# Kernel tuning notes

Hardware: AMD Instinct MI355X
Metric: run time of the kernel (lower is better)

Reference implementation:

```python
import math
import jax, jax.numpy as jnp
from jax import lax

D_MODEL = 1024
BATCH = 8
SEQ = 2048
DEPTH = 4


f32 = jnp.float32

GRID_W = 64
CTX_LEN = 256
D_MIX = D_MODEL
POOL_WIDTH = D_MIX // 4
POOL_WINDOWS = (2, 4, 8, 16)
POOL_GROUP = POOL_WIDTH // len(POOL_WINDOWS)
SSM_WIDTH = D_MIX // 4
SSM_GROUP_CH = 16
SSM_GROUPS = SSM_WIDTH // SSM_GROUP_CH
SSM_STATE = 64
ATTN_WIDTH = D_MIX - POOL_WIDTH - SSM_WIDTH
HEAD_DIM = 64
N_HEADS = ATTN_WIDTH // HEAD_DIM
N_KV_HEADS = 2
GROUP = N_HEADS // N_KV_HEADS
KV_WIDTH = N_KV_HEADS * HEAD_DIM
WINDOW = 128
BLOCK = 128
ROPE_BASE = 10000.0
ROPE_FREQS = HEAD_DIM // 4
IN_SPLITS = (POOL_WIDTH, POOL_WIDTH + SSM_WIDTH, POOL_WIDTH + SSM_WIDTH + ATTN_WIDTH,
             POOL_WIDTH + SSM_WIDTH + ATTN_WIDTH + KV_WIDTH)
IN_WIDTH = POOL_WIDTH + SSM_WIDTH + ATTN_WIDTH + 2 * KV_WIDTH
D_FF = -(-8 * D_MODEL // (3 * 256)) * 256
N_MOD = 6
EPS = 1e-6


def _rms(x, g):
    x32 = x.astype(f32)
    y = x32 * lax.rsqrt(jnp.mean(x32 * x32, axis=-1, keepdims=True) + EPS)
    return y * g.astype(f32)


def _rmsnorm(x, g):
    return _rms(x, g).astype(x.dtype)


def _axial_rope_tables(L):
    rows = L // GRID_W
    pos = jnp.arange(L)
    row = jnp.repeat(jnp.arange(rows), GRID_W, total_repeat_length=L).astype(f32)
    col = (pos % GRID_W).astype(f32)
    inv = jnp.power(ROPE_BASE, -jnp.arange(ROPE_FREQS, dtype=f32) / ROPE_FREQS)
    ang = jnp.stack([row[:, None] * inv, col[:, None] * inv], axis=1)
    return jnp.cos(ang), jnp.sin(ang)


def _apply_axial_rope(x, cos, sin):
    xs = x.reshape(x.shape[:-1] + (2, 2, ROPE_FREQS))
    x1, x2 = xs[..., 0, :], xs[..., 1, :]
    c = cos[None, :, None]
    s = sin[None, :, None]
    return jnp.stack([x1 * c - x2 * s, x2 * c + x1 * s], axis=-2).reshape(x.shape)


def _pool_mixer(u, pool_w, pool_scale):
    B, L, _ = u.shape
    u32 = u.astype(f32)
    cs = jnp.pad(jnp.cumsum(u32, axis=1), ((0, 0), (1, 0), (0, 0)))
    us = u32.reshape(B, L, len(POOL_WINDOWS), POOL_GROUP)
    css = cs.reshape(B, L + 1, len(POOL_WINDOWS), POOL_GROUP)
    t = jnp.arange(L)
    diffs = []
    for gi, w in enumerate(POOL_WINDOWS):
        lo = jnp.clip(t - w // 2, 0, L)
        hi = jnp.clip(t + w // 2, 0, L)
        csg = css[:, :, gi]
        mean = (csg[:, hi] - csg[:, lo]) / (hi - lo).astype(f32)[None, :, None]
        diffs.append(mean - us[:, :, gi])
    d = jnp.stack(diffs, axis=2)
    y = jnp.einsum('blgc,gcd->blgd', d, pool_w.astype(f32)).reshape(B, L, POOL_WIDTH)
    return (y * pool_scale.astype(f32)).astype(u.dtype)


def _scan_op(left, right):
    a_l, b_l = left
    a_r, b_r = right
    return a_l * a_r, a_r * b_l + b_r


def _linear_scan(a_bar, bu, s0):
    if s0 is not None:
        bu = bu.at[:, 0].add(a_bar * s0)
    a_full = jnp.broadcast_to(a_bar, bu.shape)
    _, s = lax.associative_scan(_scan_op, (a_full, bu), axis=1)
    return s


def _ssm_discretize(a_re, a_im, log_dt, b_re, b_im):
    lam = lax.complex(jnp.minimum(a_re.astype(f32), -1e-4), a_im.astype(f32))
    dt = jnp.exp(log_dt.astype(f32))[:, None]
    a_bar = jnp.exp(lam * dt)
    b = lax.complex(b_re.astype(f32), b_im.astype(f32))
    b_bar = ((a_bar - 1.0) / lam)[..., None] * b
    return a_bar, b_bar


def _ssm_mixer(u_x, u_c, a_re, a_im, log_dt, b_re, b_im, c_re, c_im, d_skip, glu_w, glu_b, need_ctx):
    B, L, _ = u_x.shape
    Lc = u_c.shape[1]
    ux = u_x.astype(f32).reshape(B, L, SSM_GROUPS, SSM_GROUP_CH)
    uc = u_c.astype(f32).reshape(B, Lc, SSM_GROUPS, SSM_GROUP_CH)
    dg = d_skip.astype(f32).reshape(SSM_GROUPS, SSM_GROUP_CH)
    y_x = dg * ux
    y_c = dg * uc if need_ctx else None
    for direction in (0, 1):
        a_bar, b_bar = _ssm_discretize(a_re[direction], a_im[direction], log_dt[direction],
                                       b_re[direction], b_im[direction])
        cmat = lax.complex(c_re[direction].astype(f32), c_im[direction].astype(f32))
        bu_c = jnp.einsum('gpc,blgc->blgp', b_bar, uc)
        bu_x = jnp.einsum('gpc,blgc->blgp', b_bar, ux)
        if direction == 1:
            bu_c = jnp.flip(bu_c, axis=1)
            bu_x = jnp.flip(bu_x, axis=1)
        s_c = _linear_scan(a_bar, bu_c, None)
        s_x = _linear_scan(a_bar, bu_x, s_c[:, -1])
        if direction == 1:
            s_c = jnp.flip(s_c, axis=1)
            s_x = jnp.flip(s_x, axis=1)
        y_x = y_x + jnp.real(jnp.einsum('gcp,blgp->blgc', cmat, s_x))
        if need_ctx:
            y_c = y_c + jnp.real(jnp.einsum('gcp,blgp->blgc', cmat, s_c))

    def glu(y):
        y = jax.nn.gelu(y.reshape(y.shape[0], y.shape[1], SSM_WIDTH))
        return y * jax.nn.sigmoid(y @ glu_w.astype(f32) + glu_b.astype(f32))

    out_x = glu(y_x).astype(u_x.dtype)
    out_c = glu(y_c).astype(u_c.dtype) if need_ctx else None
    return out_x, out_c


def _attn_mixer(q_x, k_x, v_x, q_c, k_c, v_c, q_norm, k_norm, sink, cos, sin, need_ctx):
    B, L, _ = q_x.shape
    Lc = k_c.shape[1]
    nb = L // BLOCK
    scale = HEAD_DIM ** -0.5
    q = _apply_axial_rope(_rms(q_x.reshape(B, L, N_HEADS, HEAD_DIM), q_norm), cos, sin)
    k = _apply_axial_rope(_rms(k_x.reshape(B, L, N_KV_HEADS, HEAD_DIM), k_norm), cos, sin)
    v = v_x.reshape(B, L, N_KV_HEADS, HEAD_DIM)
    kc = _rms(k_c.reshape(B, Lc, N_KV_HEADS, HEAD_DIM), k_norm)
    vc = v_c.reshape(B, Lc, N_KV_HEADS, HEAD_DIM)
    sink_g = sink.astype(f32).reshape(N_KV_HEADS, GROUP)

    qb = q.reshape(B, nb, BLOCK, N_KV_HEADS, GROUP, HEAD_DIM)

    def band(t):
        tp = jnp.pad(t, ((0, 0), (BLOCK, BLOCK), (0, 0), (0, 0)))
        tp = tp.reshape(B, nb + 2, BLOCK, N_KV_HEADS, HEAD_DIM)
        return jnp.concatenate([tp[:, :-2], tp[:, 1:-1], tp[:, 2:]], axis=2)

    kb, vb = band(k), band(v)
    s_win = jnp.einsum('bnqhgd,bnkhd->bnhgqk', qb, kb) * scale
    blk = jnp.arange(nb)[:, None, None]
    q_pos = blk * BLOCK + jnp.arange(BLOCK)[None, :, None]
    k_pos = (blk - 1) * BLOCK + jnp.arange(3 * BLOCK)[None, None, :]
    valid = (jnp.abs(k_pos - q_pos) <= WINDOW) & (k_pos >= 0) & (k_pos < L)
    s_win = jnp.where(valid[None, :, None, None], s_win, -jnp.inf)
    s_ctx = jnp.einsum('bnqhgd,bchd->bnhgqc', qb, kc) * scale
    s_sink = jnp.broadcast_to(sink_g[None, None, :, :, None, None], s_win.shape[:-1] + (1,))
    p = jax.nn.softmax(jnp.concatenate([s_win, s_ctx, s_sink], axis=-1), axis=-1)
    o = (jnp.einsum('bnhgqk,bnkhd->bnqhgd', p[..., :3 * BLOCK], vb.astype(f32))
         + jnp.einsum('bnhgqc,bchd->bnqhgd', p[..., 3 * BLOCK:3 * BLOCK + Lc], vc.astype(f32)))
    out_x = o.reshape(B, L, ATTN_WIDTH).astype(q_x.dtype)

    out_c = None
    if need_ctx:
        qc = _rms(q_c.reshape(B, Lc, N_HEADS, HEAD_DIM), q_norm).reshape(B, Lc, N_KV_HEADS, GROUP, HEAD_DIM)
        sc = jnp.einsum('bqhgd,bkhd->bhgqk', qc, kc) * scale
        sc_sink = jnp.broadcast_to(sink_g[None, :, :, None, None], sc.shape[:-1] + (1,))
        pc = jax.nn.softmax(jnp.concatenate([sc, sc_sink], axis=-1), axis=-1)
        oc = jnp.einsum('bhgqk,bkhd->bqhgd', pc[..., :Lc], vc.astype(f32))
        out_c = oc.reshape(B, Lc, ATTN_WIDTH).astype(q_c.dtype)
    return out_x, out_c


def _mixing(hx, hc, w_in, w_out, pool_w, pool_scale, a_re, a_im, log_dt, b_re, b_im, c_re, c_im,
            d_skip, glu_w, glu_b, q_norm, k_norm, sink, cos, sin, need_ctx):
    pool_x, ssm_x, q_x, k_x, v_x = jnp.split(hx @ w_in, IN_SPLITS, axis=-1)
    pool_c, ssm_c, q_c, k_c, v_c = jnp.split(hc @ w_in, IN_SPLITS, axis=-1)
    po_x = _pool_mixer(pool_x, pool_w, pool_scale)
    so_x, so_c = _ssm_mixer(ssm_x, ssm_c, a_re, a_im, log_dt, b_re, b_im, c_re, c_im,
                            d_skip, glu_w, glu_b, need_ctx)
    ao_x, ao_c = _attn_mixer(q_x, k_x, v_x, q_c, k_c, v_c, q_norm, k_norm, sink, cos, sin, need_ctx)
    out_x = jnp.concatenate([po_x, so_x, ao_x], axis=-1) @ w_out
    out_c = None
    if need_ctx:
        po_c = _pool_mixer(pool_c, pool_w, pool_scale)
        out_c = jnp.concatenate([po_c, so_c, ao_c], axis=-1) @ w_out
    return out_x, out_c


def _swiglu(h, w_gate, w_up, w_down):
    return (jax.nn.silu(h @ w_gate) * (h @ w_up)) @ w_down


def setup_inputs(seed: int = 0) -> dict:
    key = jax.random.key(seed)
    ks = jax.random.split(key, 32)
    nrm = jax.random.normal
    D = D_MODEL
    a_im0 = math.pi * jnp.arange(SSM_STATE, dtype=f32)
    return {
        "x": nrm(ks[0], (BATCH, SEQ, D), f32),
        "c": nrm(ks[1], (BATCH, D), f32),
        "ctx": nrm(ks[2], (BATCH, CTX_LEN, D), f32),
        "c_ctx": nrm(ks[3], (D,), f32),
        "w_mod": nrm(ks[4], (DEPTH, D, N_MOD * D), f32) * (0.5 * D ** -0.5),
        "b_mod": nrm(ks[5], (DEPTH, N_MOD * D), f32) * 0.02,
        "norm_mix": 1.0 + 0.02 * nrm(ks[6], (DEPTH, D), f32),
        "norm_ffn": 1.0 + 0.02 * nrm(ks[7], (DEPTH, D), f32),
        "w_in": nrm(ks[8], (DEPTH, D, IN_WIDTH), f32) * D ** -0.5,
        "w_out": nrm(ks[9], (DEPTH, D_MIX, D), f32) * D_MIX ** -0.5,
        "pool_w": nrm(ks[10], (DEPTH, len(POOL_WINDOWS), POOL_GROUP, POOL_GROUP), f32) * POOL_GROUP ** -0.5,
        "pool_scale": 1.0 + 0.1 * nrm(ks[11], (DEPTH, POOL_WIDTH), f32),
        "ssm_a_re": -0.5 + 0.01 * nrm(ks[12], (DEPTH, 2, SSM_GROUPS, SSM_STATE), f32),
        "ssm_a_im": a_im0 + 0.01 * nrm(ks[13], (DEPTH, 2, SSM_GROUPS, SSM_STATE), f32),
        "ssm_log_dt": jax.random.uniform(ks[14], (DEPTH, 2, SSM_GROUPS), f32,
                                         math.log(1e-3), math.log(1e-1)),
        "ssm_b_re": nrm(ks[15], (DEPTH, 2, SSM_GROUPS, SSM_STATE, SSM_GROUP_CH), f32) * (0.5 / SSM_GROUP_CH) ** 0.5,
        "ssm_b_im": nrm(ks[16], (DEPTH, 2, SSM_GROUPS, SSM_STATE, SSM_GROUP_CH), f32) * (0.5 / SSM_GROUP_CH) ** 0.5,
        "ssm_c_re": nrm(ks[17], (DEPTH, 2, SSM_GROUPS, SSM_GROUP_CH, SSM_STATE), f32) * (0.5 / SSM_STATE) ** 0.5,
        "ssm_c_im": nrm(ks[18], (DEPTH, 2, SSM_GROUPS, SSM_GROUP_CH, SSM_STATE), f32) * (0.5 / SSM_STATE) ** 0.5,
        "ssm_d": nrm(ks[19], (DEPTH, SSM_WIDTH), f32),
        "ssm_glu_w": nrm(ks[20], (DEPTH, SSM_WIDTH, SSM_WIDTH), f32) * SSM_WIDTH ** -0.5,
# ... rest of the reference not shown
```

## Files before the change

### kernel.hip

```cpp
#include <hip/hip_runtime.h>
#include <hip/hip_cooperative_groups.h>
#include <stdint.h>
#include <stdio.h>
namespace cg = cooperative_groups;

#ifndef MEGA
#define MEGA 1
#endif

typedef unsigned short bf16_t;
using bf16x8 = __attribute__((ext_vector_type(8))) short;
using f32x4 = __attribute__((ext_vector_type(4))) float;
using f32x16 = __attribute__((ext_vector_type(16))) float;
#define DI __device__ __forceinline__
#define MFMA16(a, b, c) __builtin_amdgcn_mfma_f32_16x16x32_bf16((a), (b), (c), 0, 0, 0)
#define MFMA32(a, b, c) __builtin_amdgcn_mfma_f32_32x32x16_bf16((a), (b), (c), 0, 0, 0)

constexpr int NLAT = 16384, NROW = 18432, DM = 1024, INW = 1280, DFF = 2816;
constexpr int LDS_PHASE = 65536;
constexpr int LDS_BYTES = LDS_PHASE + 16;
constexpr int NTHREADS = 256;

constexpr size_t OFF_XRES = 0;
constexpr size_t OFF_H = OFF_XRES + (size_t)NROW * DM * 4;
// ... 325 lines not shown
    glds_tile(A + (size_t)m0 * K, Bt + (size_t)n0 * K, K, 0, sA, sB, 0, w, lane);
  }
  for (int s = blockIdx.x; s < ntiles; s += gridDim.x) {
    int m0, n0; tile_of(s, m0, n0);
    const bool has_next = s + (int)gridDim.x < ntiles;
    int m0n = 0, n0n = 0;
    if (has_next) tile_of(s + gridDim.x, m0n, n0n);
    f32x4 acc[4][4];
#pragma unroll
    for (int m = 0; m < 4; ++m)
#pragma unroll
      for (int n = 0; n < 4; ++n) acc[m][n] = f32x4{0.f, 0.f, 0.f, 0.f};
    const bf16_t* gA = A + (size_t)m0 * K;
    const bf16_t* gB = Bt + (size_t)n0 * K;
    asm volatile("s_waitcnt vmcnt(0)" ::: "memory");
    __syncthreads();
    for (int kt = 0; kt < nk; ++kt) {
      const int cur = kt & 1;
      if (kt + 1 < nk) glds_tile(gA, gB, K, kt + 1, sA, sB, cur ^ 1, w, lane);
      else if (has_next) glds_tile(A + (size_t)m0n * K, Bt + (size_t)n0n * K, K, 0, sA, sB, 0, w, lane);
      const bf16_t* cA = sA + cur * 128 * 64 + (wr * 64 + fr) * 64;
      const bf16_t* cB = sB + cur * 128 * 64 + (wc * 64 + fr) * 64;
#pragma unroll
      for (int ks = 0; ks < 2; ++ks) {
        bf16x8 af[4], bfr[4];
#pragma unroll
        for (int m = 0; m < 4; ++m) af[m] = *(const bf16x8*)(cA + m * 16 * 64 + (((ks * 4 + fq) ^ (fr & 7)) * 8));
#pragma unroll
        for (int n = 0; n < 4; ++n) bfr[n] = *(const bf16x8*)(cB + n * 16 * 64 + (((ks * 4 + fq) ^ (fr & 7)) * 8));
        __builtin_amdgcn_s_setprio(1);
#pragma unroll
        for (int m = 0; m < 4; ++m)
#pragma unroll
          for (int n = 0; n < 4; ++n) acc[m][n] = MFMA16(bfr[n], af[m], acc[m][n]);
        __builtin_amdgcn_s_setprio(0);
      }
      if (kt + 1 < nk) {
        asm volatile("s_waitcnt vmcnt(0)" ::: "memory");
        __syncthreads();
      }
    }
    if (EPI == 0) {
      bf16_t* C = (bf16_t*)(P.ws + OFF_PROJ);
      const int col0 = n0 + wc * 64;
      if (col0 >= 512 && col0 < 1152) {
        const bool isq = col0 < 1024;
        const float* nw = (isq ? P.q_norm : P.k_norm) + l * 64 + fq * 4;
        const float2* ROPE = (const float2*)(P.ws + OFF_ROPE);
        float nwv[4][4];
#pragma unroll
        for (int n = 0; n < 4; ++n)
#pragma unroll
          for (int j = 0; j < 4; ++j) nwv[n][j] = nw[n * 16 + j];
#pragma unroll
        for (int m = 0; m < 4; ++m) {
          float ss = 0.f;
#pragma unroll
          for (int n = 0; n < 4; ++n)
#pragma unroll
            for (int j = 0; j < 4; ++j) ss += acc[m][n][j] * acc[m][n][j];
          ss += __shfl_xor(ss, 16);
          ss += __shfl_xor(ss, 32);
          const float rs = rsqrtf(ss * (1.f / 64.f) + 1e-6f) * (isq ? 0.125f * 1.4426950408889634f : 1.f);
#pragma unroll
          for (int n = 0; n < 4; ++n)
#pragma unroll
            for (int j = 0; j < 4; ++j) acc[m][n][j] *= rs * nwv[n][j];
          const int row = m0 + wr * 64 + m * 16 + fr;
          if (row < NLAT) {
            const int t = row & 2047;
#pragma unroll
            for (int a = 0; a < 2; ++a) {
              const int v = a == 0 ? (t >> 6) : (t & 63);
#pragma unroll
              for (int j = 0; j < 4; ++j) {
                const float2 cssn = ROPE[v * 16 + fq * 4 + j];
                const float x1 = acc[m][2 * a][j], x2 = acc[m][2 * a + 1][j];
                acc[m][2 * a][j] = x1 * cssn.x - x2 * cssn.y;
                acc[m][2 * a + 1][j] = x2 * cssn.x + x1 * cssn.y;
              }
            }
          }
        }
      }
      if (col0 >= 1152) {
        bf16_t* VT = (bf16_t*)(P.ws + OFF_VT);
#pragma unroll
        for (int m = 0; m < 4; ++m) {
          const int row = m0 + wr * 64 + m * 16 + fr;
#pragma unroll
          for (int n = 0; n < 4; ++n)
#pragma unroll
            for (int j = 0; j < 4; ++j) VT[(size_t)(col0 - 1152 + n * 16 + fq * 4 + j) * NROW + row] = f2bf(acc[m][n][j]);
        }
      } else {
#pragma unroll
        for (int m = 0; m < 4; ++m) {
          const int row = m0 + wr * 64 + m * 16 + fr;
#pragma unroll
          for (int n = 0; n < 4; ++n) {
            const int col = col0 + n * 16 + fq * 4;
            *(uint2*)(C + (size_t)row * N + col) = make_uint2(pack2(acc[m][n][0], acc[m][n][1]), pack2(acc[m][n][2], acc[m][n][3]));
          }
        }
      }
    } else if (EPI == 1) {
      float* XR = (float*)(P.ws + OFF_XRES);
      const float* MOD = (const float*)(P.ws + OFF_MOD);
      const int mr = m0 < NLAT ? (m0 >> 11) : 8;
      const float* gp = MOD + (size_t)(l * 9 + mr) * 6144 + gidx * 1024 + n0 + wc * 64 + fq * 4;
      float4 gg[4];
#pragma unroll
      for (int n = 0; n < 4; ++n) gg[n] = *(const float4*)(gp + n * 16);
      float* xbase = XR + (size_t)(m0 + wr * 64 + fr) * 1024 + n0 + wc * 64 + fq * 4;
      float4 xv[4][4];
#pragma unroll
      for (int m = 0; m < 4; ++m)
#pragma unroll
        for (int n = 0; n < 4; ++n) xv[m][n] = *(const float4*)(xbase + (size_t)m * 16 * 1024 + n * 16);
      float* obase = final_out ? P.out + (size_t)(m0 + wr * 64 + fr) * 1024 + n0 + wc * 64 + fq * 4 : xbase;
#pragma unroll
      for (int m = 0; m < 4; ++m)
#pragma unroll
        for (int n = 0; n < 4; ++n) {
          float4 o;
          o.x = xv[m][n].x + gg[n].x * acc[m][n][0]; o.y = xv[m][n].y + gg[n].y * acc[m][n][1];
          o.z = xv[m][n].z + gg[n].z * acc[m][n][2]; o.w = xv[m][n].w + gg[n].w * acc[m][n][3];
          *(float4*)(obase + (size_t)m * 16 * 1024 + n * 16) = o;
        }
    } else {
      bf16_t* ACT = (bf16_t*)(P.ws + OFF_ACT);
#pragma unroll
      for (int m = 0; m < 4; ++m) {
        const int row = m0 + wr * 64 + m * 16 + fr;
#pragma unroll
        for (int i = 0; i < 2; ++i) {
          const int col = (n0 >> 1) + wc * 32 + i * 16 + fq * 4;
          float o[4];
#pragma unroll
          for (int j = 0; j < 4; ++j) { const float gt = acc[m][2 * i][j], up = acc[m][2 * i + 1][j]; o[j] = gt * frcp(1.f + __expf(-gt)) * up; }
          *(uint2*)(ACT + (size_t)row * DFF + col) = make_uint2(pack2(o[0], o[1]), pack2(o[2], o[3]));
        }
      }
    }
  }
}

DI void attn_item(const Params& P, int l, int item, char* smem) {
  const int tid = otid(), lane = tid & 63, w = tid >> 6, r = lane & 31, h = lane >> 5;
  bf16_t* sK = (bf16_t*)smem;
  bf16_t* sV = sK + 32 * 72;
  const bf16_t* PROJ = (const bf16_t*)(P.ws + OFF_PROJ);
  bf16_t* CAT = (bf16_t*)(P.ws + OFF_CAT);
  const float2* ROPE = (const float2*)(P.ws + OFF_ROPE);
  const bool ctxq = item >= 1024;
  int b, kvh, qb;
  if (!ctxq) { b = item >> 7; kvh = (item >> 6) & 1; qb = item & 63; }
  else { const int it = item - 1024; b = it >> 4; kvh = (it >> 3) & 1; qb = it & 7; }
  const int q0 = qb * 32, head = kvh * 4 + w;
  const int qp = q0 + r;
  const int qrow = ctxq ? NLAT + b * 256 + qp : b * 2048 + qp;
  bf16x8 qf[4];
  {
    const bf16_t* qptr = PROJ + (size_t)qrow * INW + 512 + head * 64 + 8 * h;
#pragma unroll
    for (int s = 0; s < 4; ++s) qf[s] = *(const bf16x8*)(qptr + 16 * s);
  }
  int i_lo = 0, nwin = 0;
  if (!ctxq) {
    i_lo = q0 < 128 ? (128 - q0) >> 5 : 0;
    int i_hi = (2144 - q0) >> 5; if (i_hi > 8) i_hi = 8;
    nwin = i_hi - i_lo + 1;
  }
  const int nt = nwin + 8;
  const int key = tid >> 3, t8 = tid & 7;
  const int vd = tid >> 2, vc = tid & 3;
  const bf16_t* VT = (const bf16_t*)(P.ws + OFF_VT) + (size_t)(kvh * 64 + vd) * NROW + vc * 8;
  float m_run = P.sink[l * 8 + head] * 1.4426950408889634f;
  float l_run = h == 0 ? 1.f : 0.f;
  f32x16 oacc[2];
#pragma unroll
  for (int i = 0; i < 16; ++i) { oacc[0][i] = 0.f; oacc[1][i] = 0.f; }
  auto tile_row0 = [&](int t) -> size_t {
    const bool kc = t >= nwin;
    const int start = kc ? 32 * (t - nwin) : q0 - 128 + 32 * (i_lo + t);
    return (size_t)((kc ? NLAT + b * 256 : b * 2048) + start);
  };
  auto tile_load = [&](int t, uint4& kr, uint4& vr) {
    if (t < nt) {
      const size_t krow0 = tile_row0(t);
      kr = *(const uint4*)(PROJ + (krow0 + key) * INW + 1024 + kvh * 64 + t8 * 8);
      vr = *(const uint4*)(VT + krow0);
    }
  };
  uint4 kr0, kr1, kr2, kr3, vr0, vr1, vr2, vr3;
  kr0 = kr1 = kr2 = kr3 = vr0 = vr1 = vr2 = vr3 = make_uint4(0u, 0u, 0u, 0u);
  tile_load(0, kr0, vr0); tile_load(1, kr1, vr1); tile_load(2, kr2, vr2); tile_load(3, kr3, vr3);
  constexpr int TILE_E = 32 * 72 + 64 * 40;
  *(uint4*)(sK + key * 72 + t8 * 8) = kr0;
  *(uint4*)(sV + vd * 40 + vc * 8) = vr0;
  tile_load(4, kr0, vr0);
  __syncthreads();
  auto tile_step = [&](int t, uint4& knext, uint4& vnext) {
    const bool kc = t >= nwin;
    const int start = kc ? 32 * (t - nwin) : q0 - 128 + 32 * (i_lo + t);
    if (t + 1 < nt) {
      bf16_t* nb = sK + ((t + 1) & 1) * TILE_E;
      *(uint4*)(nb + key * 72 + t8 * 8) = knext;
      *(uint4*)(nb + 32 * 72 + vd * 40 + vc * 8) = vnext;
      tile_load(t + 5, knext, vnext);
    }
    const bf16_t* sKc = sK + (t & 1) * TILE_E;
    const bf16_t* sVc = sKc + 32 * 72;
    f32x16 sacc;
#pragma unroll
    for (int i = 0; i < 16; ++i) sacc[i] = 0.f;
    {
      bf16x8 kf[4];
#pragma unroll
      for (int s = 0; s < 4; ++s) kf[s] = *(const bf16x8*)(sKc + r * 72 + 16 * s + 8 * h);
      __builtin_amdgcn_s_setprio(1);
#pragma unroll
      for (int s = 0; s < 4; ++s) sacc = MFMA32(kf[s], qf[s], sacc);
      __builtin_amdgcn_s_setprio(0);
    }
    float mx = -INFINITY;
    if (!kc && (start < q0 - 97 || start > q0 + 97)) {
#pragma unroll
      for (int i = 0; i < 16; ++i) {
        const int d = start + crow32(i, h) - qp;
        if (d > 128 || d < -128) sacc[i] = -INFINITY;
      }
    }
#pragma unroll
    for (int i = 0; i < 16; ++i) mx = fmaxf(mx, sacc[i]);
    mx = fmaxf(mx, __shfl_xor(mx, 32));
    const float m_new = fmaxf(m_run, mx);
    const float alpha = __builtin_amdgcn_exp2f(m_run - m_new);
    m_run = m_new;
    float psum = 0.f;
#pragma unroll
    for (int i = 0; i < 16; ++i) { sacc[i] = __builtin_amdgcn_exp2f(sacc[i] - m_new); psum += sacc[i]; }
    l_run = l_run * alpha + psum;
#pragma unroll
    for (int i = 0; i < 16; ++i) { oacc[0][i] *= alpha; oacc[1][i] *= alpha; }
    bf16x8 pf[2];
#pragma unroll
    for (int s2 = 0; s2 < 2; ++s2)
      pf[s2] = __builtin_bit_cast(bf16x8, make_uint4(pack2(sacc[8 * s2 + 0], sacc[8 * s2 + 1]), pack2(sacc[8 * s2 + 2], sacc[8 * s2 + 3]),
                                                      pack2(sacc[8 * s2 + 4], sacc[8 * s2 + 5]), pack2(sacc[8 * s2 + 6], sacc[8 * s2 + 7])));
#pragma unroll
    for (int db = 0; db < 2; ++db)
#pragma unroll
      for (int s2 = 0; s2 < 2; ++s2) {
        const bf16_t* vrow = sVc + (32 * db + r) * 40 + 16 * s2 + 4 * h;
        const uint2 lo = *(const uint2*)(vrow), hi = *(const uint2*)(vrow + 8);
        const bf16x8 vf = __builtin_bit_cast(bf16x8, make_uint4(lo.x, lo.y, hi.x, hi.y));
        oacc[db] = MFMA32(vf, pf[s2], oacc[db]);
      }
    __syncthreads();
  };
  for (int t0 = 0; t0 < nt; t0 += 4) {
    tile_step(t0, kr1, vr1);
    if (t0 + 1 < nt) tile_step(t0 + 1, kr2, vr2);
    if (t0 + 2 < nt) tile_step(t0 + 2, kr3, vr3);
    if (t0 + 3 < nt) tile_step(t0 + 3, kr0, vr0);
  }
  const float ltot = l_run + __shfl_xor(l_run, 32);
  const float inv = frcp(ltot);
  bf16_t* op = CAT + (size_t)qrow * 1024 + 512 + head * 64;
#pragma unroll
  for (int db = 0; db < 2; ++db)
#pragma unroll
    for (int g4 = 0; g4 < 4; ++g4) {
      const int d = 32 * db + 8 * g4 + 4 * h;
      *(uint2*)(op + d) = make_uint2(pack2(oacc[db][4 * g4 + 0] * inv, oacc[db][4 * g4 + 1] * inv), pack2(oacc[db][4 * g4 + 2] * inv, oacc[db][4 * g4 + 3] * inv));
    }
}

template <int HALF>
DI void pool_diffs(const float (&u)[48], bf16_t* sd, int tid, int t0, int Lseq) {
  float s = 0.f;
#pragma unroll
  for (int i = 8 - HALF; i < 8 + HALF; ++i) s += u[i];
#pragma unroll
  for (int tt = 0; tt < 32; ++tt) {
    if (tt > 0) s += u[8 + tt + HALF - 1] - u[8 + tt - HALF - 1];
    const int t = t0 + tt;
    const int cnt = min(t + HALF, Lseq) - max(t - HALF, 0);
    sd[tt * 264 + tid] = f2bf(s * frcp((float)cnt) - u[8 + tt]);
  }
}

DI void pool_item(const Params& P, int l, int item, char* smem) {
  const int tid = otid();
  bf16_t* sd = (bf16_t*)smem;
  const bf16_t* PROJ = (const bf16_t*)(P.ws + OFF_PROJ);
  bf16_t* CAT = (bf16_t*)(P.ws + OFF_CAT);
  const int row0 = item * 32;
  const int seqstart = row0 < NLAT ? (row0 & ~2047) : NLAT + ((row0 - NLAT) & ~255);
  const int Lseq = row0 < NLAT ? 2048 : 256;
  const int t0 = row0 - seqstart;
  const int gi = __builtin_amdgcn_readfirstlane(tid >> 6);
  {
    float u[48];
#pragma unroll
    for (int i = 0; i < 48; ++i) {
      const int t = t0 - 8 + i;
      const int tc = min(max(t, 0), Lseq - 1);
      const float v = bf2f(PROJ[(size_t)(seqstart + tc) * INW + tid]);
      u[i] = (t >= 0 && t < Lseq) ? v : 0.f;
    }
    if (gi == 0) pool_diffs<1>(u, sd, tid, t0, Lseq);
    else if (gi == 1) pool_diffs<2>(u, sd, tid, t0, Lseq);
    else if (gi == 2) pool_diffs<4>(u, sd, tid, t0, Lseq);
    else pool_diffs<8>(u, sd, tid, t0, Lseq);
  }
  const int lane = tid & 63, fr = lane & 15, fq = lane >> 4;
  const bf16_t* wt = (const bf16_t*)(P.ws + OFF_POOLT) + (size_t)(l * 4 + gi) * 4096 + (size_t)fr * 64 + fq * 8;
  bf16x8 bfr[2][4];
#pragma unroll
  for (int ks = 0; ks < 2; ++ks)
#pragma unroll
    for (int n = 0; n < 4; ++n) bfr[ks][n] = *(const bf16x8*)(wt + n * 16 * 64 + ks * 32);
  float4 sc4[4];
#pragma unroll
  for (int n = 0; n < 4; ++n) sc4[n] = *(const float4*)(P.pool_scale + l * 256 + gi * 64 + n * 16 + fq * 4);
  __syncthreads();
  f32x4 acc[2][4];
#pragma unroll
  for (int m = 0; m < 2; ++m)
#pragma unroll
    for (int n = 0; n < 4; ++n) acc[m][n] = f32x4{0.f, 0.f, 0.f, 0.f};
#pragma unroll
  for (int ks = 0; ks < 2; ++ks) {
    bf16x8 af[2];
#pragma unroll
    for (int m = 0; m < 2; ++m) af[m] = *(const bf16x8*)(sd + (m * 16 + fr) * 264 + gi * 64 + ks * 32 + fq * 8);
#pragma unroll
    for (int m = 0; m < 2; ++m)
#pragma unroll
      for (int n = 0; n < 4; ++n) acc[m][n] = MFMA16(bfr[ks][n], af[m], acc[m][n]);
  }
#pragma unroll
  for (int m = 0; m < 2; ++m)
#pragma unroll
    for (int n = 0; n < 4; ++n)
      *(uint2*)(CAT + (size_t)(row0 + m * 16 + fr) * 1024 + gi * 64 + n * 16 + fq * 4) =
          make_uint2(pack2(acc[m][n][0] * sc4[n].x, acc[m][n][1] * sc4[n].y), pack2(acc[m][n][2] * sc4[n].z, acc[m][n][3] * sc4[n].w));
}

DI int chunk_rowbase(int b, int kap) { return kap < 4 ? NLAT + b * 256 + kap * 64 : b * 2048 + (kap - 4) * 64; }

DI void ssm1_item(const Params& P, int l, int item) {
  const int tid = otid(), lane = tid & 63, w = tid >> 6, n = lane & 15, q = lane >> 4;
  const int g = item / 36, dir = (item / 18) & 1, cb = item % 18;
  const int tb = (l * 16 + g) * 2 + dir;
  const int col = cb * 16 + n, b = col / 36, kap = col % 36;
  const bf16_t* up = (const bf16_t*)(P.ws + OFF_PROJ) + (size_t)chunk_rowbase(b, kap) * INW + 256 + g * 16 + 8 * (q & 1) + (size_t)(q >> 1) * INW;
  const bf16_t* ep = (const bf16_t*)(P.ws + OFF_ETAB) + (size_t)tb * 131072 + (size_t)((2 * w) * 16 + n) * 1024 + 8 * q;
  f32x4 acc0 = {0.f, 0.f, 0.f, 0.f}, acc1 = {0.f, 0.f, 0.f, 0.f};
#pragma unroll 8
  for (int ks = 0; ks < 32; ++ks) {
    const bf16x8 bq = *(const bf16x8*)(up + (size_t)(2 * ks) * INW);
    const bf16x8 a0 = *(const bf16x8*)(ep + ks * 32);
    const bf16x8 a1 = *(const bf16x8*)(ep + 16 * 1024 + ks * 32);
    acc0 = MFMA16(a0, bq, acc0);
    acc1 = MFMA16(a1, bq, acc1);
  }
  float* SL = (float*)(P.ws + OFF_SLOC) + ((size_t)((b * 16 + g) * 2 + dir) * 36 + kap) * 128;
  *(float4*)(SL + (2 * w) * 16 + 4 * q) = make_float4(acc0[0], acc0[1], acc0[2], acc0[3]);
  *(float4*)(SL + (2 * w + 1) * 16 + 4 * q) = make_float4(acc1[0], acc1[1], acc1[2], acc1[3]);
}

DI void ssm3_item(const Params& P, int l, int item, char* smem) {
  const int tid = otid(), lane = tid & 63, w = tid >> 6, n = lane & 15, q = lane >> 4;
  const int g = item / 36, dir = (item / 18) & 1, cb = item % 18;
  const int tb = (l * 16 + g) * 2 + dir;
  bf16_t* sst = (bf16_t*)smem;
  bf16_t* sK = sst + 16 * 128;
  char* sU = (char*)(sK + 64 * 256);
  const bf16_t* PROJ = (const bf16_t*)(P.ws + OFF_PROJ);
  struct U8 { uint4 v0, v1, v2, v3, v4, v5, v6, v7; };
  U8 ureg;
  const int bsel = tid >> 6, sp = tid & 63;
  const int bs_raw = (cb * 16) / 36 + bsel;
  const bool scan_on = tid < 128 && bs_raw <= (cb * 16 + 15) / 36;
  const int bs = scan_on ? bs_raw : (cb * 16) / 36;
  float lr[36], li[36];
  {
    const uint4* src = (const uint4*)((const bf16_t*)(P.ws + OFF_KTAB) + (size_t)tb * 16384) + tid;
    uint4 k0 = src[0], k1 = src[256], k2 = src[512], k3 = src[768], k4 = src[1024], k5 = src[1280], k6 = src[1536], k7 = src[1792];
    const float* SL = (const float*)(P.ws + OFF_SLOC) + (size_t)((bs * 16 + g) * 2 + dir) * 36 * 128 + sp;
#pragma unroll
    for (int step = 0; step < 36; ++step) {
      const int kap = dir == 0 ? step : (step < 4 ? 3 - step : 39 - step);
      lr[step] = SL[kap * 128]; li[step] = SL[kap * 128 + 64];
    }
    auto uload = [&](int i, int hf) {
      const int idx = tid + 256 * i, row = idx >> 1, half = idx & 1, nn = row >> 5, off = (row & 31) + 32 * hf;
      const int colg = cb * 16 + nn;
      return *(const uint4*)(PROJ + (size_t)(chunk_rowbase(colg / 36, colg % 36) + off) * INW + 256 + g * 16 + half * 8);
    };
    ureg.v0 = uload(0, 0); ureg.v1 = uload(1, 0); ureg.v2 = uload(2, 0); ureg.v3 = uload(3, 0);
    ureg.v4 = uload(0, 1); ureg.v5 = uload(1, 1); ureg.v6 = uload(2, 1); ureg.v7 = uload(3, 1);
    uint4* d = (uint4*)sK + tid;
    d[0] = k0; d[256] = k1; d[512] = k2; d[768] = k3; d[1024] = k4; d[1280] = k5; d[1536] = k6; d[1792] = k7;
  }
  if (scan_on) {
    const float2 aT = ((const float2*)(P.ws + OFF_AT))[tb * 64 + sp];
    float sr = 0.f, si = 0.f;
#pragma unroll
    for (int step = 0; step < 36; ++step) {
      const int kap = dir == 0 ? step : (step < 4 ? 3 - step : 39 - step);
      const int nloc = bs * 36 + kap - cb * 16;
      if (nloc >= 0 && nloc < 16) { sst[nloc * 128 + sp] = f2bf(sr); sst[nloc * 128 + 64 + sp] = f2bf(si); }
      const float nr = aT.x * sr - aT.y * si + lr[step], ni = aT.x * si + aT.y * sr + li[step];
      sr = nr; si = ni;
    }
  }
  const bf16_t* FT = (const bf16_t*)(P.ws + OFF_FTAB) + (size_t)tb * 131072 + (size_t)n * 128 + 8 * q;
  float* Y = (float*)(P.ws + OFF_YSSM) + (size_t)(dir * 16 + g) * NROW * 16;
  const bf16x8 zero8 = {0, 0, 0, 0, 0, 0, 0, 0};
  {
    const int colg = cb * 16 + n;
    const bool valid = true;
    const int kapc = n;
    const int rowbase = chunk_rowbase(colg / 36, colg % 36);
    f32x4 acc[16];
#pragma unroll
// ... 46 lines not shown
#pragma unroll
      for (int o2 = 0; o2 < 8; ++o2)
#pragma unroll
        for (int k2 = 0; k2 < 4; ++k2) acc[8 * oh + o2] = MFMA16(fa[o2][k2], sb[k2], acc[8 * oh + o2]);
    }
    if (valid) {
#pragma unroll
      for (int oi = 0; oi < 16; ++oi)
        *(float4*)(Y + (size_t)(rowbase + w + 4 * oi) * 16 + 4 * q) = make_float4(acc[oi][0], acc[oi][1], acc[oi][2], acc[oi][3]);
    }
  }
}

DI void glu_item(const Params& P, int l, int item, char* smem) {
  const int tid = otid(), lane = tid & 63, w = tid >> 6, fr = lane & 15, fq = lane >> 4;
  bf16_t* sG = (bf16_t*)smem;
  const int row0 = item * 64;
  const bf16_t* PROJ = (const bf16_t*)(P.ws + OFF_PROJ);
  const float* Y0 = (const float*)(P.ws + OFF_YSSM);
  const float* Y1 = Y0 + (size_t)NROW * 256;
  bf16_t* CAT = (bf16_t*)(P.ws + OFF_CAT);
#pragma unroll 4
  for (int i = 0; i < 16; ++i) {
    const int rr = tid >> 2, c4 = i * 16 + (tid & 3) * 4;
    const size_t row = (size_t)(row0 + rr);
    const float4 a = *(const float4*)(Y0 + ((size_t)i * NROW + row) * 16 + (tid & 3) * 4), bb = *(const float4*)(Y1 + ((size_t)i * NROW + row) * 16 + (tid & 3) * 4);
    const float4 dd = *(const float4*)(P.ssm_d + l * 256 + c4);
    const uint2 ur = *(const uint2*)(PROJ + row * INW + 256 + c4);
    float y[4] = {dd.x * bflo(ur.x) + a.x + bb.x, dd.y * bfhi(ur.x) + a.y + bb.y, dd.z * bflo(ur.y) + a.z + bb.z, dd.w * bfhi(ur.y) + a.w + bb.w};
#pragma unroll
    for (int j = 0; j < 4; ++j) {
      const float v = y[j];
      const float u = 0.7978845608028654f * (v + 0.044715f * v * v * v);
      const float th = 1.f - 2.f * frcp(1.f + __expf(2.f * u));
      y[j] = 0.5f * v * (1.f + th);
    }
    *(uint2*)(sG + rr * 264 + c4) = make_uint2(pack2(y[0], y[1]), pack2(y[2], y[3]));
  }
  __syncthreads();
  f32x4 acc[4][4];
#pragma unroll
  for (int m = 0; m < 4; ++m)
#pragma unroll
    for (int nn = 0; nn < 4; ++nn) acc[m][nn] = f32x4{0.f, 0.f, 0.f, 0.f};
  const bf16_t* GT = (const bf16_t*)(P.ws + OFF_GLUT) + (size_t)l * 65536 + (size_t)(w * 64 + fr) * 256 + fq * 8;
#pragma unroll 4
  for (int ks = 0; ks < 8; ++ks) {
    bf16x8 af[4], bfr[4];
#pragma unroll
    for (int m = 0; m < 4; ++m) af[m] = *(const bf16x8*)(sG + (m * 16 + fr) * 264 + ks * 32 + fq * 8);
#pragma unroll
    for (int nn = 0; nn < 4; ++nn) bfr[nn] = *(const bf16x8*)(GT + (size_t)nn * 16 * 256 + ks * 32);
#pragma unroll
    for (int m = 0; m < 4; ++m)
#pragma unroll
      for (int nn = 0; nn < 4; ++nn) acc[m][nn] = MFMA16(bfr[nn], af[m], acc[m][nn]);
  }
#pragma unroll
  for (int m = 0; m < 4; ++m) {
    const int rr = m * 16 + fr;
#pragma unroll
    for (int nn = 0; nn < 4; ++nn) {
      const int col = w * 64 + nn * 16 + fq * 4;
      const float4 gb = *(const float4*)(P.glu_b + l * 256 + col);
      const uint2 gr = *(const uint2*)(sG + rr * 264 + col);
      const float z0 = acc[m][nn][0] + gb.x, z1 = acc[m][nn][1] + gb.y, z2 = acc[m][nn][2] + gb.z, z3 = acc[m][nn][3] + gb.w;
      const float o0 = bflo(gr.x) * frcp(1.f + __expf(-z0)), o1 = bfhi(gr.x) * frcp(1.f + __expf(-z1));
      const float o2 = bflo(gr.y) * frcp(1.f + __expf(-z2)), o3 = bfhi(gr.y) * frcp(1.f + __expf(-z3));
      *(uint2*)(CAT + (size_t)(row0 + rr) * 1024 + 256 + col) = make_uint2(pack2(o0, o1), pack2(o2, o3));
    }
  }
}

#define XB_TMO      128
#define XB_XCNT(j)  (256  + 64 * (j))
#define XB_XSUB(j)  (1280 + 64 * (j))
#define XB_XGEN(j)  (2304 + 64 * (j))
#define XB_TOP      3328
#define XB_TOPGEN   3392
#define XCD_BAR_WORDS 3456
#define XB_SPIN_CAP (1u << 21)
#define LAS __attribute__((address_space(3)))

__device__ __forceinline__ unsigned xb_ld(unsigned* p)              { return __hip_atomic_load(p, __ATOMIC_RELAXED, __HIP_MEMORY_SCOPE_AGENT); }
__device__ __forceinline__ unsigned xb_add(unsigned* p, unsigned v) { return __hip_atomic_fetch_add(p, v, __ATOMIC_RELAXED, __HIP_MEMORY_SCOPE_AGENT); }
__device__ __forceinline__ unsigned xb_xcc_id() { return (unsigned)__builtin_amdgcn_s_getreg((3 << 11) | 20) & 0xFu; }
#define XB_SPIN(cond, bar) do { unsigned _sp = 0; while (cond) { __builtin_amdgcn_s_sleep(1); \
    if ((++_sp & 255u) == 0u) { if (xb_ld(&(bar)[XB_TMO])) break; if (_sp > XB_SPIN_CAP) { atomicAdd(&(bar)[XB_TMO], 1u); break; } } } } while (0)

struct XcdBarrier {
    unsigned* bar; unsigned x;
    volatile LAS unsigned* st;
};

__device__ __forceinline__ XcdBarrier xcd_barrier_post(unsigned* bar, volatile LAS unsigned* st) {
    XcdBarrier b; b.bar = bar; b.x = xb_xcc_id(); b.st = st;
    if (threadIdx.x == 0) (void)xb_add(&bar[XB_XCNT(b.x)], 1u);
    return b;
}
__device__ __forceinline__ void xcd_barrier_complete(unsigned* bar, unsigned x, unsigned& nloc, unsigned& nx) {
    const unsigned G = gridDim.x * gridDim.y * gridDim.z;
    unsigned sum, cnt, mine, sp = 0u;
    for (;;) {
        sum = 0u; cnt = 0u; mine = 0u;
#pragma unroll
        for (unsigned j = 0; j < 16; ++j) { const unsigned c = xb_ld(&bar[XB_XCNT(j)]); sum += c; cnt += (c > 0u) ? 1u : 0u; mine = (j == x) ? c : mine; }
        if (sum == G) break;
        __builtin_amdgcn_s_sleep(1);
        if ((++sp & 255u) == 0u) { if (xb_ld(&bar[XB_TMO])) break; if (sp > XB_SPIN_CAP) { atomicAdd(&bar[XB_TMO], 1u); break; } }
    }
    nloc = mine > 0u ? mine : 1u; nx = cnt > 0u ? cnt : 1u;
}

__device__ __forceinline__ void xcd_barrier(const XcdBarrier& b) {
    asm volatile("s_waitcnt vmcnt(0)" ::: "memory");
    __syncthreads();
    if (threadIdx.x == 0) {
        unsigned* bar = b.bar;
        __builtin_amdgcn_s_waitcnt(0);
        unsigned nloc = b.st[0], nx = b.st[1];
        if (nloc == 0u) { xcd_barrier_complete(bar, b.x, nloc, nx); b.st[0] = nloc; b.st[1] = nx; }
        const unsigned old = xb_add(&bar[XB_XSUB(b.x)], 1u);
        const unsigned gen = old / nloc;
        if (old + 1u == (gen + 1u) * nloc) {
            __builtin_amdgcn_fence(__ATOMIC_RELEASE, "agent");
            asm volatile("s_waitcnt vmcnt(0)" ::: "memory");
            const unsigned og = xb_add(&bar[XB_TOP], 1u);
            const unsigned tg = og / nx;
            if (og + 1u == (tg + 1u) * nx) xb_add(&bar[XB_TOPGEN], 1u);
            else XB_SPIN(xb_ld(&bar[XB_TOPGEN]) == tg, bar);
            __builtin_amdgcn_fence(__ATOMIC_ACQUIRE, "agent");
            xb_add(&bar[XB_XGEN(b.x)], 1u);
            asm volatile("s_waitcnt vmcnt(0)" ::: "memory");
        } else {
            XB_SPIN(xb_ld(&bar[XB_XGEN(b.x)]) == gen, bar);
            __builtin_amdgcn_fence(__ATOMIC_ACQUIRE, "agent");
            asm volatile("s_waitcnt vmcnt(0)" ::: "memory");
        }
    }
    __syncthreads();
}


constexpr int NPHASES = 1 + 4 * 9;

template <int SP>
DI void run_sub(const Params& P, int l, char* smem) {
  const bool last = l == 3;
  const int rows_act = last ? NLAT : NROW;
  if constexpr (SP == 9) { ph_prologue(P, smem); }
  else if constexpr (SP == 0) { ph_norm(P, l, 0, NROW); }
  else if constexpr (SP == 1) { ph_gemm<0>(P, l, (const bf16_t*)(P.ws + OFF_H), (const bf16_t*)(P.ws + OFF_WIN) + l * W_IN_E, NROW, INW, DM, 0, false, smem); }
  else if constexpr (SP == 2) {
    const int nattn = last ? 1024 : 1152;
    const int total = nattn + 576;
    for (int it = blockIdx.x; it < total; it += gridDim.x) {
      if (it < nattn) attn_item(P, l, it, smem);
      else ssm1_item(P, l, it - nattn);
      __syncthreads();
    }
  }
  else if constexpr (SP == 3) {
    const int npool = rows_act / 32;
    for (int it = blockIdx.x; it < 576 + npool; it += gridDim.x) {
      if (it < 576) ssm3_item(P, l, it, smem);
      else pool_item(P, l, it - 576, smem);
      __syncthreads();
    }
  }
  else if constexpr (SP == 4) { for (int it = blockIdx.x; it < rows_act / 64; it += gridDim.x) { glu_item(P, l, it, smem); __syncthreads(); } }
  else if constexpr (SP == 5) { ph_gemm<1>(P, l, (const bf16_t*)(P.ws + OFF_CAT), (const bf16_t*)(P.ws + OFF_WOUT) + l * W_OUT_E, rows_act, DM, DM, 2, false, smem); }
  else if constexpr (SP == 6) { ph_norm(P, l, 1, rows_act); }
  else if constexpr (SP == 7) { ph_gemm<2>(P, l, (const bf16_t*)(P.ws + OFF_H), (const bf16_t*)(P.ws + OFF_WGU) + l * W_GU_E, rows_act, 2 * DFF, DM, 0, false, smem); }
  else if constexpr (SP == 8) { ph_gemm<1>(P, l, (const bf16_t*)(P.ws + OFF_ACT), (const bf16_t*)(P.ws + OFF_WD) + l * W_D_E, rows_act, DM, DFF, 5, last, smem); }
}

DI void run_phase(const Params& P, int ph, char* smem) {
  if (ph == 0) { run_sub<9>(P, 0, smem); return; }
  const int l = (ph - 1) / 9, sp = (ph - 1) % 9;
  switch (sp) {
    case 0: run_sub<0>(P, l, smem); break;
    case 1: run_sub<1>(P, l, smem); break;
    case 2: run_sub<2>(P, l, smem); break;
    case 3: run_sub<3>(P, l, smem); break;
    case 4: run_sub<4>(P, l, smem); break;
    case 5: run_sub<5>(P, l, smem); break;
    case 6: run_sub<6>(P, l, smem); break;
    case 7: run_sub<7>(P, l, smem); break;
    case 8: run_sub<8>(P, l, smem); break;
  }
}

extern __shared__ __attribute__((aligned(16))) char dyn_smem[];

#if !MEGA
template <int SP> __global__ void __launch_bounds__(NTHREADS, 2) k_sub(Params P, int l) { run_sub<SP>(P, l, dyn_smem); }
#endif

#if MEGA
__global__ void __launch_bounds__(NTHREADS, 2) k_mega(Params P) {
  cg::grid_group grid = cg::this_grid();
  uint4* xbw = (uint4*)(dyn_smem + LDS_PHASE);
  if (threadIdx.x == 0) *xbw = make_uint4(0u, 0u, 0u, 0u);
  __syncthreads();
  XcdBarrier xb = xcd_barrier_post((unsigned*)(P.ws + OFF_BAR), (volatile LAS unsigned*)xbw);
  run_sub<9>(P, 0, dyn_smem);
  if (P.ws == nullptr) grid.sync();
  xcd_barrier(xb);
#pragma unroll 1
  for (int l = 0; l < 4; ++l) {
    run_sub<0>(P, l, dyn_smem); xcd_barrier(xb);
    run_sub<1>(P, l, dyn_smem); xcd_barrier(xb);
    run_sub<2>(P, l, dyn_smem); xcd_barrier(xb);
    run_sub<3>(P, l, dyn_smem); xcd_barrier(xb);
    run_sub<4>(P, l, dyn_smem); xcd_barrier(xb);
    run_sub<5>(P, l, dyn_smem); xcd_barrier(xb);
    run_sub<6>(P, l, dyn_smem); xcd_barrier(xb);
    run_sub<7>(P, l, dyn_smem); xcd_barrier(xb);
    run_sub<8>(P, l, dyn_smem);
    if (l < 3) xcd_barrier(xb);
  }
}
#define OCC_KERNEL k_mega
#else
#define OCC_KERNEL k_sub<1>
#endif

extern "C" void kernel_launch(void* const* d_in, const int* in_sizes, int n_in, void* d_out, int out_size, void* d_ws, size_t ws_size,
                              hipStream_t stream) {
  if (n_in < 28 || ws_size < WS_END) { fprintf(stderr, "kernel_launch: bad inputs (n_in %d, ws %zu < %zu)\n", n_in, ws_size, (size_t)WS_END); return; }
  Params P{};
  const float** pp = (const float**)&P;
  for (int i = 0; i < 28; ++i) pp[i] = (const float*)d_in[i];
  P.out = (float*)d_out;
  P.ws = (char*)d_ws;
  static int grid_blocks = 0;
  if (!grid_blocks) {
    int dev = 0, cus = 0, per_cu = 0;
    hipGetDevice(&dev);
    hipDeviceGetAttribute(&cus, hipDeviceAttributeMultiprocessorCount, dev);
#if MEGA
    hipFuncSetAttribute((const void*)k_mega, hipFuncAttributeMaxDynamicSharedMemorySize, LDS_BYTES);
#endif
#if !MEGA
    hipFuncSetAttribute((const void*)k_sub<0>, hipFuncAttributeMaxDynamicSharedMemorySize, LDS_BYTES);
    hipFuncSetAttribute((const void*)k_sub<1>, hipFuncAttributeMaxDynamicSharedMemorySize, LDS_BYTES);
    hipFuncSetAttribute((const void*)k_sub<2>, hipFuncAttributeMaxDynamicSharedMemorySize, LDS_BYTES);
    hipFuncSetAttribute((const void*)k_sub<3>, hipFuncAttributeMaxDynamicSharedMemorySize, LDS_BYTES);
    hipFuncSetAttribute((const void*)k_sub<4>, hipFuncAttributeMaxDynamicSharedMemorySize, LDS_BYTES);
    hipFuncSetAttribute((const void*)k_sub<5>, hipFuncAttributeMaxDynamicSharedMemorySize, LDS_BYTES);
    hipFuncSetAttribute((const void*)k_sub<6>, hipFuncAttributeMaxDynamicSharedMemorySize, LDS_BYTES);
    hipFuncSetAttribute((const void*)k_sub<7>, hipFuncAttributeMaxDynamicSharedMemorySize, LDS_BYTES);
    hipFuncSetAttribute((const void*)k_sub<8>, hipFuncAttributeMaxDynamicSharedMemorySize, LDS_BYTES);
    hipFuncSetAttribute((const void*)k_sub<9>, hipFuncAttributeMaxDynamicSharedMemorySize, LDS_BYTES);
#endif
    hipOccupancyMaxActiveBlocksPerMultiprocessor(&per_cu, (const void*)OCC_KERNEL, NTHREADS, LDS_BYTES);
    if (per_cu < 1) per_cu = 1;
    if (per_cu > 2) per_cu = 2;
    grid_blocks = cus * per_cu;
  }
#if MEGA
  hipMemsetAsync((char*)d_ws + OFF_BAR, 0, BAR_BYTES, stream);
  void* args[] = {&P};
  hipError_t e = hipLaunchCooperativeKernel((const void*)k_mega, dim3(grid_blocks), dim3(NTHREADS), args, LDS_BYTES, stream);
  if (e != hipSuccess) fprintf(stderr, "cooperative launch failed: %s (grid %d)\n", hipGetErrorString(e), grid_blocks);
#else
  const dim3 G(grid_blocks), T(NTHREADS);
  k_sub<9><<<G, T, LDS_BYTES, stream>>>(P, 0);
  for (int l = 0; l < 4; ++l) {
    k_sub<0><<<G, T, LDS_BYTES, stream>>>(P, l);
    k_sub<1><<<G, T, LDS_BYTES, stream>>>(P, l);
    k_sub<2><<<G, T, LDS_BYTES, stream>>>(P, l);
    k_sub<3><<<G, T, LDS_BYTES, stream>>>(P, l);
    k_sub<4><<<G, T, LDS_BYTES, stream>>>(P, l);
    k_sub<5><<<G, T, LDS_BYTES, stream>>>(P, l);
    k_sub<6><<<G, T, LDS_BYTES, stream>>>(P, l);
    k_sub<7><<<G, T, LDS_BYTES, stream>>>(P, l);
    k_sub<8><<<G, T, LDS_BYTES, stream>>>(P, l);
  }
#endif
}
```

Baseline: 3.386 ms.

## Replace online-softmax running max with a fixed bound from norm weights

Drops the per-tile running-max reduction and accumulator rescaling in the banded attention loop. It uses a fixed exponent offset derived from the maximum absolute q_norm and k_norm weights, which bound the logits after RMS-normalised q and k, clamped against the sink logit and a cap. This removes the max reductions, a cross-lane shuffle and 32 rescaling multiplies per tile. It also removes the setprio hints around the QK MFMAs. The risk is precision loss or underflow if the bound is loose, because the offset is capped at 60 and real logits may sit far below it.

New measurement: 3.380 ms. Within noise of the previous version (-0.2%).

```diff
diff --git a/kernel.hip b/kernel.hip
--- a/kernel.hip
+++ b/kernel.hip
@@ -525,8 +525,15 @@
   const int key = tid >> 3, t8 = tid & 7;
   const int vd = tid >> 2, vc = tid & 3;
   const bf16_t* VT = (const bf16_t*)(P.ws + OFF_VT) + (size_t)(kvh * 64 + vd) * NROW + vc * 8;
-  float m_run = P.sink[l * 8 + head] * 1.4426950408889634f;
-  float l_run = h == 0 ? 1.f : 0.f;
+  float c_off;
+  {
+    float wq = fabsf(P.q_norm[l * 64 + lane]), wk = fabsf(P.k_norm[l * 64 + lane]);
+#pragma unroll
+    for (int m = 32; m >= 1; m >>= 1) { wq = fmaxf(wq, __shfl_xor(wq, m)); wk = fmaxf(wk, __shfl_xor(wk, m)); }
+    const float sink2 = P.sink[l * 8 + head] * 1.4426950408889634f;
+    c_off = fminf(fmaxf(8.f * 1.4426950408889634f * 1.02f * wq * wk, sink2), 60.f);
+  }
+  float l_run = h == 0 ? __builtin_amdgcn_exp2f(P.sink[l * 8 + head] * 1.4426950408889634f - c_off) : 0.f;
   f32x16 oacc[2];
 #pragma unroll
   for (int i = 0; i < 16; ++i) { oacc[0][i] = 0.f; oacc[1][i] = 0.f; }
@@ -564,16 +571,11 @@
     f32x16 sacc;
 #pragma unroll
     for (int i = 0; i < 16; ++i) sacc[i] = 0.f;
-    {
-      bf16x8 kf[4];
-#pragma unroll
-      for (int s = 0; s < 4; ++s) kf[s] = *(const bf16x8*)(sKc + r * 72 + 16 * s + 8 * h);
-      __builtin_amdgcn_s_setprio(1);
-#pragma unroll
-      for (int s = 0; s < 4; ++s) sacc = MFMA32(kf[s], qf[s], sacc);
-      __builtin_amdgcn_s_setprio(0);
-    }
-    float mx = -INFINITY;
+#pragma unroll
+    for (int s = 0; s < 4; ++s) {
+      const bf16x8 kf = *(const bf16x8*)(sKc + r * 72 + 16 * s + 8 * h);
+      sacc = MFMA32(kf, qf[s], sacc);
+    }
     if (!kc && (start < q0 - 97 || start > q0 + 97)) {
 #pragma unroll
       for (int i = 0; i < 16; ++i) {
@@ -581,18 +583,10 @@
         if (d > 128 || d < -128) sacc[i] = -INFINITY;
       }
     }
-#pragma unroll
-    for (int i = 0; i < 16; ++i) mx = fmaxf(mx, sacc[i]);
-    mx = fmaxf(mx, __shfl_xor(mx, 32));
-    const float m_new = fmaxf(m_run, mx);
-    const float alpha = __builtin_amdgcn_exp2f(m_run - m_new);
-    m_run = m_new;
     float psum = 0.f;
 #pragma unroll
-    for (int i = 0; i < 16; ++i) { sacc[i] = __builtin_amdgcn_exp2f(sacc[i] - m_new); psum += sacc[i]; }
-    l_run = l_run * alpha + psum;
-#pragma unroll
-    for (int i = 0; i < 16; ++i) { oacc[0][i] *= alpha; oacc[1][i] *= alpha; }
+    for (int i = 0; i < 16; ++i) { sacc[i] = __builtin_amdgcn_exp2f(sacc[i] - c_off); psum += sacc[i]; }
+    l_run += psum;
     bf16x8 pf[2];
 #pragma unroll
     for (int s2 = 0; s2 < 2; ++s2)
```

## Process two 32-query subtiles per attention work item to reuse K/V tiles

Applied to the files above, without the earlier changes.

Each attention work item now covers 64 query rows (two 32-row subtiles) instead of 32, so every K/V tile staged in LDS feeds twice as many MFMAs. The window tile count rises by one to cover the wider query span, and the number of attention items is halved. This cuts global K/V loads and per-tile synchronisation overhead per query. In exchange it doubles accumulator registers per thread, which may lower occupancy, and it halves the item count available for load balancing.

After: 3.343 ms. Within noise of the previous version (-1.3%).

```diff
diff --git a/kernel.hip b/kernel.hip
--- a/kernel.hip
+++ b/kernel.hip
@@ -501,35 +501,35 @@
   bf16_t* sV = sK + 32 * 72;
   const bf16_t* PROJ = (const bf16_t*)(P.ws + OFF_PROJ);
   bf16_t* CAT = (bf16_t*)(P.ws + OFF_CAT);
-  const float2* ROPE = (const float2*)(P.ws + OFF_ROPE);
-  const bool ctxq = item >= 1024;
+  const bool ctxq = item >= 512;
   int b, kvh, qb;
-  if (!ctxq) { b = item >> 7; kvh = (item >> 6) & 1; qb = item & 63; }
-  else { const int it = item - 1024; b = it >> 4; kvh = (it >> 3) & 1; qb = it & 7; }
-  const int q0 = qb * 32, head = kvh * 4 + w;
-  const int qp = q0 + r;
-  const int qrow = ctxq ? NLAT + b * 256 + qp : b * 2048 + qp;
-  bf16x8 qf[4];
-  {
-    const bf16_t* qptr = PROJ + (size_t)qrow * INW + 512 + head * 64 + 8 * h;
-#pragma unroll
-    for (int s = 0; s < 4; ++s) qf[s] = *(const bf16x8*)(qptr + 16 * s);
+  if (!ctxq) { b = item >> 6; kvh = (item >> 5) & 1; qb = item & 31; }
+  else { const int it = item - 512; b = it >> 3; kvh = (it >> 2) & 1; qb = it & 3; }
+  const int q0 = qb * 64, head = kvh * 4 + w;
+  const int qrow0 = (ctxq ? NLAT + b * 256 : b * 2048) + q0 + r;
+  bf16x8 qf[2][4];
+#pragma unroll
+  for (int u = 0; u < 2; ++u) {
+    const bf16_t* qptr = PROJ + (size_t)(qrow0 + 32 * u) * INW + 512 + head * 64 + 8 * h;
+#pragma unroll
+    for (int s = 0; s < 4; ++s) qf[u][s] = *(const bf16x8*)(qptr + 16 * s);
   }
   int i_lo = 0, nwin = 0;
   if (!ctxq) {
     i_lo = q0 < 128 ? (128 - q0) >> 5 : 0;
-    int i_hi = (2144 - q0) >> 5; if (i_hi > 8) i_hi = 8;
+    int i_hi = (2144 - q0) >> 5; if (i_hi > 9) i_hi = 9;
     nwin = i_hi - i_lo + 1;
   }
   const int nt = nwin + 8;
   const int key = tid >> 3, t8 = tid & 7;
   const int vd = tid >> 2, vc = tid & 3;
   const bf16_t* VT = (const bf16_t*)(P.ws + OFF_VT) + (size_t)(kvh * 64 + vd) * NROW + vc * 8;
-  float m_run = P.sink[l * 8 + head] * 1.4426950408889634f;
-  float l_run = h == 0 ? 1.f : 0.f;
-  f32x16 oacc[2];
-#pragma unroll
-  for (int i = 0; i < 16; ++i) { oacc[0][i] = 0.f; oacc[1][i] = 0.f; }
+  const float sink2 = P.sink[l * 8 + head] * 1.4426950408889634f;
+  float m_run[2] = {sink2, sink2};
+  float l_run[2] = {h == 0 ? 1.f : 0.f, h == 0 ? 1.f : 0.f};
+  f32x16 oacc[2][2];
+#pragma unroll
+  for (int i = 0; i < 16; ++i) { oacc[0][0][i] = 0.f; oacc[0][1][i] = 0.f; oacc[1][0][i] = 0.f; oacc[1][1][i] = 0.f; }
   auto tile_row0 = [&](int t) -> size_t {
     const bool kc = t >= nwin;
     const int start = kc ? 32 * (t - nwin) : q0 - 128 + 32 * (i_lo + t);
@@ -561,43 +561,43 @@
     }
     const bf16_t* sKc = sK + (t & 1) * TILE_E;
     const bf16_t* sVc = sKc + 32 * 72;
-    f32x16 sacc;
-#pragma unroll
-    for (int i = 0; i < 16; ++i) sacc[i] = 0.f;
-    {
-      bf16x8 kf[4];
-#pragma unroll
-      for (int s = 0; s < 4; ++s) kf[s] = *(const bf16x8*)(sKc + r * 72 + 16 * s + 8 * h);
-      __builtin_amdgcn_s_setprio(1);
-#pragma unroll
-      for (int s = 0; s < 4; ++s) sacc = MFMA32(kf[s], qf[s], sacc);
-      __builtin_amdgcn_s_setprio(0);
-    }
-    float mx = -INFINITY;
-    if (!kc && (start < q0 - 97 || start > q0 + 97)) {
-#pragma unroll
-      for (int i = 0; i < 16; ++i) {
-        const int d = start + crow32(i, h) - qp;
-        if (d > 128 || d < -128) sacc[i] = -INFINITY;
+    bf16x8 kf[4];
+#pragma unroll
+    for (int s = 0; s < 4; ++s) kf[s] = *(const bf16x8*)(sKc + r * 72 + 16 * s + 8 * h);
+    bf16x8 pf[2][2];
+#pragma unroll
+    for (int u = 0; u < 2; ++u) {
+      f32x16 sacc;
+#pragma unroll
+      for (int i = 0; i < 16; ++i) sacc[i] = 0.f;
+#pragma unroll
+      for (int s = 0; s < 4; ++s) sacc = MFMA32(kf[s], qf[u][s], sacc);
+      const int q0u = q0 + 32 * u;
+      if (!kc && (start < q0u - 97 || start > q0u + 97)) {
+#pragma unroll
+        for (int i = 0; i < 16; ++i) {
+          const int d = start + crow32(i, h) - (q0u + r);
+          if (d > 128 || d < -128) sacc[i] = -INFINITY;
+        }
       }
-    }
-#pragma unroll
-    for (int i = 0; i < 16; ++i) mx = fmaxf(mx, sacc[i]);
-    mx = fmaxf(mx, __shfl_xor(mx, 32));
-    const float m_new = fmaxf(m_run, mx);
-    const float alpha = __builtin_amdgcn_exp2f(m_run - m_new);
-    m_run = m_new;
-    float psum = 0.f;
-#pragma unroll
-    for (int i = 0; i < 16; ++i) { sacc[i] = __builtin_amdgcn_exp2f(sacc[i] - m_new); psum += sacc[i]; }
-    l_run = l_run * alpha + psum;
-#pragma unroll
-    for (int i = 0; i < 16; ++i) { oacc[0][i] *= alpha; oacc[1][i] *= alpha; }
-    bf16x8 pf[2];
-#pragma unroll
-    for (int s2 = 0; s2 < 2; ++s2)
-      pf[s2] = __builtin_bit_cast(bf16x8, make_uint4(pack2(sacc[8 * s2 + 0], sacc[8 * s2 + 1]), pack2(sacc[8 * s2 + 2], sacc[8 * s2 + 3]),
-                                                      pack2(sacc[8 * s2 + 4], sacc[8 * s2 + 5]), pack2(sacc[8 * s2 + 6], sacc[8 * s2 + 7])));
+      float mx = -INFINITY;
+#pragma unroll
+      for (int i = 0; i < 16; ++i) mx = fmaxf(mx, sacc[i]);
+      mx = fmaxf(mx, __shfl_xor(mx, 32));
+      const float m_new = fmaxf(m_run[u], mx);
+      const float alpha = __builtin_amdgcn_exp2f(m_run[u] - m_new);
+      m_run[u] = m_new;
+      float psum = 0.f;
+#pragma unroll
+      for (int i = 0; i < 16; ++i) { sacc[i] = __builtin_amdgcn_exp2f(sacc[i] - m_new); psum += sacc[i]; }
+      l_run[u] = l_run[u] * alpha + psum;
+#pragma unroll
+      for (int i = 0; i < 16; ++i) { oacc[u][0][i] *= alpha; oacc[u][1][i] *= alpha; }
+#pragma unroll
+      for (int s2 = 0; s2 < 2; ++s2)
+        pf[u][s2] = __builtin_bit_cast(bf16x8, make_uint4(pack2(sacc[8 * s2 + 0], sacc[8 * s2 + 1]), pack2(sacc[8 * s2 + 2], sacc[8 * s2 + 3]),
+                                                           pack2(sacc[8 * s2 + 4], sacc[8 * s2 + 5]), pack2(sacc[8 * s2 + 6], sacc[8 * s2 + 7])));
+    }
 #pragma unroll
     for (int db = 0; db < 2; ++db)
 #pragma unroll
@@ -605,7 +605,8 @@
         const bf16_t* vrow = sVc + (32 * db + r) * 40 + 16 * s2 + 4 * h;
         const uint2 lo = *(const uint2*)(vrow), hi = *(const uint2*)(vrow + 8);
         const bf16x8 vf = __builtin_bit_cast(bf16x8, make_uint4(lo.x, lo.y, hi.x, hi.y));
-        oacc[db] = MFMA32(vf, pf[s2], oacc[db]);
+        oacc[0][db] = MFMA32(vf, pf[0][s2], oacc[0][db]);
+        oacc[1][db] = MFMA32(vf, pf[1][s2], oacc[1][db]);
       }
     __syncthreads();
   };
@@ -615,16 +616,20 @@
     if (t0 + 2 < nt) tile_step(t0 + 2, kr3, vr3);
     if (t0 + 3 < nt) tile_step(t0 + 3, kr0, vr0);
   }
-  const float ltot = l_run + __shfl_xor(l_run, 32);
-  const float inv = frcp(ltot);
-  bf16_t* op = CAT + (size_t)qrow * 1024 + 512 + head * 64;
-#pragma unroll
-  for (int db = 0; db < 2; ++db)
-#pragma unroll
-    for (int g4 = 0; g4 < 4; ++g4) {
-      const int d = 32 * db + 8 * g4 + 4 * h;
-      *(uint2*)(op + d) = make_uint2(pack2(oacc[db][4 * g4 + 0] * inv, oacc[db][4 * g4 + 1] * inv), pack2(oacc[db][4 * g4 + 2] * inv, oacc[db][4 * g4 + 3] * inv));
-    }
+#pragma unroll
+  for (int u = 0; u < 2; ++u) {
+    const float ltot = l_run[u] + __shfl_xor(l_run[u], 32);
+    const float inv = frcp(ltot);
+    bf16_t* op = CAT + (size_t)(qrow0 + 32 * u) * 1024 + 512 + head * 64;
+#pragma unroll
+    for (int db = 0; db < 2; ++db)
+#pragma unroll
+      for (int g4 = 0; g4 < 4; ++g4) {
+        const int d = 32 * db + 8 * g4 + 4 * h;
+        *(uint2*)(op + d) = make_uint2(pack2(oacc[u][db][4 * g4 + 0] * inv, oacc[u][db][4 * g4 + 1] * inv),
+                                       pack2(oacc[u][db][4 * g4 + 2] * inv, oacc[u][db][4 * g4 + 3] * inv));
+      }
+  }
 }
 
 template <int HALF>
@@ -977,7 +982,7 @@
   else if constexpr (SP == 0) { ph_norm(P, l, 0, NROW); }
   else if constexpr (SP == 1) { ph_gemm<0>(P, l, (const bf16_t*)(P.ws + OFF_H), (const bf16_t*)(P.ws + OFF_WIN) + l * W_IN_E, NROW, INW, DM, 0, false, smem); }
   else if constexpr (SP == 2) {
-    const int nattn = last ? 1024 : 1152;
+    const int nattn = last ? 512 : 576;
     const int total = nattn + 576;
     for (int it = blockIdx.x; it < total; it += gridDim.x) {
       if (it < nattn) attn_item(P, l, it, smem);
```
